# Kernel optimization log

Hardware: AMD Instinct MI355X
Metric: run time of the kernel (lower is better)

## Reference

```python
"""Hybrid decoder trunk: DEPTH pre-RMSNorm residual layers, each a single mixer sub-layer with two parallel token mixers
(native sparse attention and forgetting attention) on the same normalised input, Griffin-style sigmoid-gated merge,
one output projection, plain residual add, final RMSNorm.

Inputs:  x (BATCH, SEQ, D_MODEL) float32 plus per-layer stacked parameters (leading axis DEPTH).
Output:  (BATCH, SEQ, D_MODEL).
"""
import jax, jax.numpy as jnp
from jax import lax
import numpy as np

D_MODEL = 1024
BATCH = 32
SEQ = 2048
DEPTH = 4

HEAD_DIM = 64
NSA_HEADS = 16
NSA_GROUPS = 2
NSA_HPG = NSA_HEADS // NSA_GROUPS
NSA_WIDTH = NSA_HEADS * HEAD_DIM
CMP_BLOCK = 32
CMP_STRIDE = 16
CMP_HIDDEN = 2 * HEAD_DIM
SEL_BLOCK = 64
SEL_TOPK = 8
WINDOW = 512
SEL_Q_BLOCK = 64
FOX_HEADS = 16
FOX_WIDTH = FOX_HEADS * HEAD_DIM
Q_BLOCK = 128
ROPE_THETA = 10000.0
RMS_EPS = 1e-6
NEG_INF = -1e30
FORCED_SCORE = 1e4

SPLITS = (
    NSA_WIDTH,
    3 * 2 * NSA_GROUPS * HEAD_DIM,
    3 * NSA_HEADS,
    NSA_WIDTH,
    FOX_WIDTH,
    FOX_WIDTH,
    FOX_WIDTH,
    FOX_HEADS,
    FOX_WIDTH,
    2 * D_MODEL,
)
IN_COLS = sum(SPLITS)


def rms_norm(x, g):
    xf = x.astype(jnp.float32)
    y = xf * lax.rsqrt(jnp.mean(xf * xf, axis=-1, keepdims=True) + RMS_EPS)
    return (y * g.astype(jnp.float32)).astype(x.dtype)


def rope_tables(T, dtype):
    inv = ROPE_THETA ** (-jnp.arange(0, HEAD_DIM, 2, dtype=jnp.float32) / HEAD_DIM)
    ang = jnp.arange(T, dtype=jnp.float32)[:, None] * inv[None, :]
    return jnp.cos(ang).astype(dtype), jnp.sin(ang).astype(dtype)


def rope(x, cos, sin):
    d2 = HEAD_DIM // 2
    shape = (1, x.shape[1]) + (1,) * (x.ndim - 3) + (d2,)
    c, s = cos.reshape(shape), sin.reshape(shape)
    x1, x2 = x[..., :d2], x[..., d2:]
    return jnp.concatenate([x1 * c - x2 * s, x2 * c + x1 * s], axis=-1)


def masked_softmax(s, mask):
    p = jax.nn.softmax(jnp.where(mask, s, NEG_INF), axis=-1)
    return jnp.where(mask, p, 0.0)


def compress(k, pe, w1, w2):
    T = k.shape[1]
    n_cmp = (T - CMP_BLOCK) // CMP_STRIDE + 1
    idx = np.arange(n_cmp)[:, None] * CMP_STRIDE + np.arange(CMP_BLOCK)[None, :]
    blk = k[:, idx] + pe[None, None, :, None, :]
    hid = jax.nn.silu(jnp.einsum('bnlgd,ldh->bngh', blk, w1.reshape(CMP_BLOCK, HEAD_DIM, CMP_HIDDEN)))
    return jnp.einsum('bngh,hd->bngd', hid, w2)


def nsa_mixer(q, kv, gate_logits, pe_k, w1_k, w2_k, pe_v, w1_v, w2_v, cos, sin):
    B, T = q.shape[0], q.shape[1]
    G, HPG, D = NSA_GROUPS, NSA_HPG, HEAD_DIM
    scale = D ** -0.5
    q = q.reshape(B, T, NSA_HEADS, D)
    kv = kv.reshape(B, T, 6, G, D)
    k_c, v_c, k_s, v_s, k_w, v_w = [kv[:, :, i] for i in range(6)]
    t = jnp.arange(T)

    k_cmp = compress(k_c, pe_k, w1_k, w2_k)
    v_cmp = compress(v_c, pe_v, w1_v, w2_v)
    n_cmp = k_cmp.shape[1]
    qg = q.reshape(B, T, G, HPG, D)
    s_cmp = jnp.einsum('btghd,bngd->bghtn', qg, k_cmp).astype(jnp.float32) * scale
    blk_end = jnp.arange(n_cmp) * CMP_STRIDE + CMP_BLOCK - 1
    cmp_mask = blk_end[None, :] <= t[:, None]
    p_cmp = masked_softmax(s_cmp, cmp_mask)
    o_cmp = jnp.einsum('bghtn,bngd->btghd', p_cmp.astype(v_cmp.dtype), v_cmp)

    n_sel = T // SEL_BLOCK
    ci = np.arange(n_cmp)[:, None] * CMP_STRIDE
    sj = np.arange(n_sel)[None, :] * SEL_BLOCK
    overlap = jnp.asarray(((ci < sj + SEL_BLOCK) & (ci + CMP_BLOCK > sj)).astype(np.float32))
    imp = jnp.einsum('bghtn,nj->bgtj', p_cmp, overlap)
    sel_ids = jnp.arange(n_sel)
    cur = t // SEL_BLOCK
    forced = (sel_ids[None, :] == 0) | (sel_ids[None, :] == cur[:, None]) | (sel_ids[None, :] == cur[:, None] - 1)
    valid = sel_ids[None, :] * SEL_BLOCK <= t[:, None]
    score = jnp.where(forced, FORCED_SCORE, jnp.where(valid, imp, -1.0))
    k_top = min(SEL_TOPK, n_sel)
    _, sel_idx = lax.top_k(score, k_top)

    qr = rope(q, cos, sin).reshape(B, T, G, HPG, D)
    kb = rope(k_s, cos, sin).reshape(B, n_sel, SEL_BLOCK, G, D).transpose(0, 3, 1, 2, 4)
    vb = v_s.reshape(B, n_sel, SEL_BLOCK, G, D).transpose(0, 3, 1, 2, 4)
    n_qs = T // SEL_Q_BLOCK
    q_chunks = jnp.moveaxis(qr.reshape(B, n_qs, SEL_Q_BLOCK, G, HPG, D), 1, 0)
    idx_chunks = jnp.moveaxis(sel_idx.reshape(B, G, n_qs, SEL_Q_BLOCK, k_top), 2, 0)
    t_chunks = t.reshape(n_qs, SEL_Q_BLOCK)
    bi = jnp.arange(B)[:, None, None, None]
    gi = jnp.arange(G)[None, :, None, None]

    def sel_step(args):
        qc, ic, tc = args
        kg = kb[bi, gi, ic]
        vg = vb[bi, gi, ic]
        s = jnp.einsum('bqghd,bgqnld->bghqnl', qc, kg).astype(jnp.float32) * scale
        tok = ic[..., None] * SEL_BLOCK + jnp.arange(SEL_BLOCK)
        mask = (tok <= tc[None, None, :, None, None])[:, :, None]
        p = masked_softmax(s.reshape(B, G, HPG, SEL_Q_BLOCK, k_top * SEL_BLOCK),
                           mask.reshape(B, G, 1, SEL_Q_BLOCK, k_top * SEL_BLOCK))
        p = p.reshape(B, G, HPG, SEL_Q_BLOCK, k_top, SEL_BLOCK)
        return jnp.einsum('bghqnl,bgqnld->bqghd', p.astype(vg.dtype), vg)

    o_slc = lax.map(sel_step, (q_chunks, idx_chunks, t_chunks))
    o_slc = jnp.moveaxis(o_slc, 0, 1).reshape(B, T, G, HPG, D)

    kwp = jnp.pad(rope(k_w, cos, sin), ((0, 0), (WINDOW, 0), (0, 0), (0, 0)))
    vwp = jnp.pad(v_w, ((0, 0), (WINDOW, 0), (0, 0), (0, 0)))
    n_qw = T // Q_BLOCK
    qw_chunks = jnp.moveaxis(qr.reshape(B, n_qw, Q_BLOCK, G, HPG, D), 1, 0)
    starts = jnp.arange(n_qw, dtype=jnp.int32) * Q_BLOCK

    def win_step(args):
        qc, s0 = args
        kc = lax.dynamic_slice_in_dim(kwp, s0, WINDOW + Q_BLOCK, axis=1)
        vc = lax.dynamic_slice_in_dim(vwp, s0, WINDOW + Q_BLOCK, axis=1)
        tq = s0 + jnp.arange(Q_BLOCK)
        sk = s0 - WINDOW + jnp.arange(WINDOW + Q_BLOCK)
        mask = (sk[None, :] <= tq[:, None]) & (sk[None, :] > tq[:, None] - WINDOW) & (sk[None, :] >= 0)
        s = jnp.einsum('bqghd,bkgd->bghqk', qc, kc).astype(jnp.float32) * scale
        p = masked_softmax(s, mask)
        return jnp.einsum('bghqk,bkgd->bqghd', p.astype(vc.dtype), vc)

    o_win = lax.map(win_step, (qw_chunks, starts))
    o_win = jnp.moveaxis(o_win, 0, 1).reshape(B, T, G, HPG, D)

    g = jax.nn.sigmoid(gate_logits).reshape(B, T, 3, G, HPG)[..., None]
    o = g[:, :, 0] * o_cmp + g[:, :, 1] * o_slc + g[:, :, 2] * o_win
    return o.reshape(B, T, NSA_WIDTH)


def fox_mixer(q, k, v, f_logits, b_f):
    B, T = q.shape[0], q.shape[1]
    H, D = FOX_HEADS, HEAD_DIM
    scale = D ** -0.5
    q = q.reshape(B, T, H, D)
    k = k.reshape(B, T, H, D)
    v = v.reshape(B, T, H, D)
    log_f = jax.nn.log_sigmoid(f_logits.astype(jnp.float32) + b_f.astype(jnp.float32))
    F = jnp.cumsum(log_f, axis=1).transpose(0, 2, 1)
    n_q = T // Q_BLOCK
    q_chunks = jnp.moveaxis(q.reshape(B, n_q, Q_BLOCK, H, D), 1, 0)
    F_chunks = jnp.moveaxis(F.reshape(B, H, n_q, Q_BLOCK), 2, 0)
    starts = jnp.arange(n_q, dtype=jnp.int32) * Q_BLOCK
    key_pos = jnp.arange(T)

    def fox_step(args):
        qc, Fq, s0 = args
        s = jnp.einsum('bqhd,bkhd->bhqk', qc, k).astype(jnp.float32) * scale
        s = s + Fq[..., None] - F[:, :, None, :]
        mask = key_pos[None, :] <= (s0 + jnp.arange(Q_BLOCK))[:, None]
        p = masked_softmax(s, mask)
        return jnp.einsum('bhqk,bkhd->bqhd', p.astype(v.dtype), v)

    o = lax.map(fox_step, (q_chunks, F_chunks, starts))
    return jnp.moveaxis(o, 0, 1).reshape(B, T, FOX_WIDTH)


def setup_inputs(seed: int = 0) -> dict:
    key = jax.random.key(seed)
    ks = jax.random.split(key, 14)
    f32 = jnp.float32

    def nrm(k, shape, scale):
        return jax.random.normal(k, shape, f32) * scale

    return {
        'x': nrm(ks[0], (BATCH, SEQ, D_MODEL), 1.0),
        'norm_g': 1.0 + nrm(ks[1], (DEPTH, D_MODEL), 0.01),
        'w_in': nrm(ks[2], (DEPTH, D_MODEL, IN_COLS), D_MODEL ** -0.5),
        'b_forget': jax.random.uniform(ks[3], (DEPTH, FOX_HEADS), f32, 1.0, 5.0),
        'cmp_pe_k': nrm(ks[4], (DEPTH, CMP_BLOCK, HEAD_DIM), 0.1),
        'cmp_w1_k': nrm(ks[5], (DEPTH, CMP_BLOCK * HEAD_DIM, CMP_HIDDEN), (CMP_BLOCK * HEAD_DIM) ** -0.5),
        'cmp_w2_k': nrm(ks[6], (DEPTH, CMP_HIDDEN, HEAD_DIM), CMP_HIDDEN ** -0.5),
        'cmp_pe_v': nrm(ks[7], (DEPTH, CMP_BLOCK, HEAD_DIM), 0.1),
        'cmp_w1_v': nrm(ks[8], (DEPTH, CMP_BLOCK * HEAD_DIM, CMP_HIDDEN), (CMP_BLOCK * HEAD_DIM) ** -0.5),
        'cmp_w2_v': nrm(ks[9], (DEPTH, CMP_HIDDEN, HEAD_DIM), CMP_HIDDEN ** -0.5),
        'w_proj_nsa': nrm(ks[10], (DEPTH, NSA_WIDTH, D_MODEL), NSA_WIDTH ** -0.5),
        'w_proj_fox': nrm(ks[11], (DEPTH, FOX_WIDTH, D_MODEL), FOX_WIDTH ** -0.5),
        'w_out': nrm(ks[12], (DEPTH, D_MODEL, D_MODEL), D_MODEL ** -0.5),
        'final_g': 1.0 + nrm(ks[13], (D_MODEL,), 0.01),
    }


def reference(x, norm_g, w_in, b_forget, cmp_pe_k, cmp_w1_k, cmp_w2_k, cmp_pe_v, cmp_w1_v, cmp_w2_v,
              w_proj_nsa, w_proj_fox, w_out, final_g):
    T = x.shape[1]
    cos, sin = rope_tables(T, x.dtype)
    split_at = np.cumsum(SPLITS)[:-1].tolist()
    for l in range(DEPTH):
        h = rms_norm(x, norm_g[l])
        proj = jnp.einsum('btd,dc->btc', h, w_in[l])
        q_a, kv_a, g_a, z_a, q_b, k_b, v_b, f_b, z_b, merge = jnp.split(proj, split_at, axis=-1)
        y_a = nsa_mixer(q_a, kv_a, g_a, cmp_pe_k[l], cmp_w1_k[l], cmp_w2_k[l],
                        cmp_pe_v[l], cmp_w1_v[l], cmp_w2_v[l], cos, sin) * jax.nn.silu(z_a)
        y_b = fox_mixer(q_b, k_b, v_b, f_b, b_forget[l]) * jax.nn.silu(z_b)
        r_a, r_b = jnp.split(merge, 2, axis=-1)
        merged = (jax.nn.sigmoid(r_a) * jnp.einsum('btc,cd->btd', y_a, w_proj_nsa[l])
                  + jax.nn.sigmoid(r_b) * jnp.einsum('btc,cd->btd', y_b, w_proj_fox[l]))
        x = x + jnp.einsum('btd,de->bte', merged, w_out[l])
    return rms_norm(x, final_g)
```

## Files before the change

### kernel.hip

```cpp
#include <hip/hip_runtime.h>
#include <hip/hip_cooperative_groups.h>
#include <cstdio>
namespace cg = cooperative_groups;

typedef __attribute__((ext_vector_type(8))) __bf16 bf16x8;
typedef __attribute__((ext_vector_type(16))) float f32x16;
typedef __attribute__((ext_vector_type(4))) float f32x4;
typedef __attribute__((ext_vector_type(2))) float f32x2;
typedef unsigned short u16;

#define TSEQ 2048
#define DM 1024
#define INC 9024
#define INCP 9216
#define C_QA 0
#define C_KV 1024
#define C_GA 1792
#define C_ZA 1840
#define C_QB 2864
#define C_KB 3888
#define C_VB 4912
#define C_QR 4912
#define C_FB 5936
#define C_ZB 5952
// ... 161 lines not shown
      uint2 o;
      o.x = pk2(v[j].x * rstd * gv[j].x, v[j].y * rstd * gv[j].y);
      o.y = pk2(v[j].z * rstd * gv[j].z, v[j].w * rstd * gv[j].w);
      *(uint2*)(hdst + (size_t)row * DM + lane * 4 + 256 * j) = o;
    }
  }
}

__device__ void final_norm_phase(float* __restrict__ x, const float* __restrict__ g, int row0, int nrows) {
  const int tid = opaque_tid();
  const int lane = tid & 63;
  const int gw = blockIdx.x * 8 + (tid >> 6), nw = gridDim.x * 8;
  float4 gv[4];
#pragma unroll
  for (int j = 0; j < 4; j++) gv[j] = *(const float4*)(g + lane * 4 + 256 * j);
  for (int row = gw; row < nrows; row += nw) {
    float* xr = x + (size_t)(row0 + row) * DM;
    float4 v[4];
    float ss = 0.f;
#pragma unroll
    for (int j = 0; j < 4; j++) {
      v[j] = *(const float4*)(xr + lane * 4 + 256 * j);
      ss += v[j].x * v[j].x + v[j].y * v[j].y + v[j].z * v[j].z + v[j].w * v[j].w;
    }
#pragma unroll
    for (int o = 32; o >= 1; o >>= 1) ss += __shfl_xor(ss, o);
    float rstd = rsqrtf(ss * (1.f / DM) + 1e-6f);
#pragma unroll
    for (int j = 0; j < 4; j++) {
      float4 o;
      o.x = v[j].x * rstd * gv[j].x; o.y = v[j].y * rstd * gv[j].y;
      o.z = v[j].z * rstd * gv[j].z; o.w = v[j].w * rstd * gv[j].w;
      *(float4*)(xr + lane * 4 + 256 * j) = o;
    }
  }
}

struct ARow {
  const u16* p; int ld;
  __device__ __forceinline__ const u16* operator()(int row, int k) const { return p + (size_t)row * ld + k; }
};
struct ACmp {
  const u16* p;
  __device__ __forceinline__ const u16* operator()(int row, int k) const {
    int t = 16 * row + (k >> 6); t = t > (TSEQ - 1) ? (TSEQ - 1) : t;
    return p + (size_t)t * INC + (k & 63);
  }
};

template <class AF>
__device__ __forceinline__ void gemm_mainloop(AF af, const u16* __restrict__ Bt, int ldb, int K, char* smem,
                                              f32x16 (&acc)[2][2], const int tid) {
  const int lane = tid & 63, r = lane & 31, h = lane >> 5, w = tid >> 6;
  const int wm = w >> 1, wn = w & 1;
  const int lrow = tid >> 3, lch = tid & 7;
  uint4 ra[4], rb[4];
  const int nk = K >> 6;
#pragma unroll
  for (int j = 0; j < 4; j++) {
    int row = lrow + 32 * j;
    ra[j] = *(const uint4*)af(row, lch * 8);
    rb[j] = *(const uint4*)(Bt + (size_t)row * ldb + lch * 8);
  }
#pragma unroll
  for (int j = 0; j < 4; j++) {
    int row = lrow + 32 * j;
    int off = row * 128 + ((lch ^ ((row >> 1) & 7)) << 4);
    *(uint4*)(smem + off) = ra[j];
    *(uint4*)(smem + 16384 + off) = rb[j];
  }
  __syncthreads();
  for (int it = 0; it < nk; it++) {
    const bool more = (it + 1) < nk;
    if (more) {
      const int k0 = (it + 1) * 64;
#pragma unroll
      for (int j = 0; j < 4; j++) {
        int row = lrow + 32 * j;
        ra[j] = *(const uint4*)af(row, k0 + lch * 8);
        rb[j] = *(const uint4*)(Bt + (size_t)row * ldb + k0 + lch * 8);
      }
    }
    const char* sa = smem + (it & 1) * 32768;
    const char* sb = sa + 16384;
#pragma unroll
    for (int kk = 0; kk < 4; kk++) {
      bf16x8 a[2], b[2];
#pragma unroll
      for (int mi = 0; mi < 2; mi++) {
        int row = wm * 64 + mi * 32 + r;
        a[mi] = ldfrag(sa + row * 128 + (((kk * 2 + h) ^ ((row >> 1) & 7)) << 4));
      }
#pragma unroll
      for (int ni = 0; ni < 2; ni++) {
        int row = wn * 64 + ni * 32 + r;
        b[ni] = ldfrag(sb + row * 128 + (((kk * 2 + h) ^ ((row >> 1) & 7)) << 4));
      }
#pragma unroll
      for (int mi = 0; mi < 2; mi++)
#pragma unroll
        for (int ni = 0; ni < 2; ni++) acc[mi][ni] = mfma32(a[mi], b[ni], acc[mi][ni]);
    }
    if (more) {
      char* sd = smem + ((it + 1) & 1) * 32768;
#pragma unroll
      for (int j = 0; j < 4; j++) {
        int row = lrow + 32 * j;
        int off = row * 128 + ((lch ^ ((row >> 1) & 7)) << 4);
        *(uint4*)(sd + off) = ra[j];
        *(uint4*)(sd + 16384 + off) = rb[j];
      }
    }
    __syncthreads();
  }
}

__device__ __forceinline__ void zero_acc(f32x16 (&acc)[2][2]) {
#pragma unroll
  for (int a = 0; a < 2; a++)
#pragma unroll
    for (int b = 0; b < 2; b++)
#pragma unroll
      for (int i = 0; i < 16; i++) acc[a][b][i] = 0.f;
}

typedef __attribute__((ext_vector_type(8))) short s16x8;
#define G_TILE_B 32768
#define G_STAGE_B 65536
__device__ __forceinline__ int g_lds_byte(int r, int c) {
  int st = (r >> 4) * 2 + (c >> 5), ob = (r & 15) * 64 + (c & 31) * 2;
  return st * 1024 + (ob ^ (((ob >> 9) & 1) << 5));
}
__device__ __forceinline__ void g_stage_rc(int b, int& R, int& C) {
  int st = b >> 10, sb = b & 1023, swz = sb ^ (((sb >> 9) & 1) << 5);
  R = (st >> 1) * 16 + swz / 64;
  C = (st & 1) * 32 + (swz % 64) / 2;
}
#define G_WAIT_V0() asm volatile("s_waitcnt vmcnt(0)" ::: "memory")

struct GTile { int pm, pn; };
__device__ __forceinline__ bool g_next(int i, int G, int c, int nM, int nN, GTile& u) {
  const int nwg = nM * nN;
  const int L = i * G + c;
  if (L >= nwg) return false;
  int wgid = L;
  { const int q = nwg / 8, r = nwg % 8, xcd = wgid % 8, off = wgid / 8; wgid = (xcd < r ? xcd * (q + 1) : r * (q + 1) + (xcd - r) * q) + off; }
  const int nig = 8 * nN, gid = wgid / nig, fm = gid * 8, gsz = (nM - fm) < 8 ? (nM - fm) : 8;
  u.pm = fm + ((wgid % nig) % gsz);
  u.pn = (wgid % nig) / gsz;
  return true;
}

__device__ __forceinline__ void g_kloop(const u16* __restrict__ Ab, const u16* __restrict__ Bb, const int K, char* smem,
                                        f32x4 (&acc)[8][4], const int tid) {
  const int wid = tid >> 6, lane = tid & 63, wr = wid >> 2, wc = wid & 3, fr = lane & 15, fq = lane >> 4;
  int sR0, sC0, sR1, sC1, sR2, sC2, sR3, sC3;
  g_stage_rc(wid * 1024 + 0 * 8192 + lane * 16, sR0, sC0);
  g_stage_rc(wid * 1024 + 1 * 8192 + lane * 16, sR1, sC1);
  g_stage_rc(wid * 1024 + 2 * 8192 + lane * 16, sR2, sC2);
  g_stage_rc(wid * 1024 + 3 * 8192 + lane * 16, sR3, sC3);
  const long o0 = (long)sR0 * K + sC0, o1 = (long)sR1 * K + sC1, o2 = (long)sR2 * K + sC2, o3 = (long)sR3 * K + sC3;
#define G_STAGE(buf, kt)                                                                                              \
  {                                                                                                                  \
    char* sa_ = smem + (buf) * G_STAGE_B + wid * 1024;                                                               \
    char* sb_ = sa_ + G_TILE_B;                                                                                      \
    const u16* ga_ = Ab + (kt) * 64;                                                                                 \
    const u16* gb_ = Bb + (kt) * 64;                                                                                 \
    __builtin_amdgcn_global_load_lds((const unsigned*)(ga_ + o0), (unsigned*)(sa_), 16, 0, 0);                       \
    __builtin_amdgcn_global_load_lds((const unsigned*)(gb_ + o0), (unsigned*)(sb_), 16, 0, 0);                       \
    __builtin_amdgcn_global_load_lds((const unsigned*)(ga_ + o1), (unsigned*)(sa_ + 8192), 16, 0, 0);                \
    __builtin_amdgcn_global_load_lds((const unsigned*)(gb_ + o1), (unsigned*)(sb_ + 8192), 16, 0, 0);                \
    __builtin_amdgcn_global_load_lds((const unsigned*)(ga_ + o2), (unsigned*)(sa_ + 16384), 16, 0, 0);               \
    __builtin_amdgcn_global_load_lds((const unsigned*)(gb_ + o2), (unsigned*)(sb_ + 16384), 16, 0, 0);               \
    __builtin_amdgcn_global_load_lds((const unsigned*)(ga_ + o3), (unsigned*)(sa_ + 24576), 16, 0, 0);               \
    __builtin_amdgcn_global_load_lds((const unsigned*)(gb_ + o3), (unsigned*)(sb_ + 24576), 16, 0, 0);               \
  }
  const int nt = K >> 6;
  G_STAGE(0, 0);
  G_WAIT_V0();
  __syncthreads();
  for (int t = 0; t < nt; ++t) {
    const int cur = t & 1;
    if (t + 1 < nt) G_STAGE(cur ^ 1, t + 1);
    const char* sa = smem + cur * G_STAGE_B;
    const char* sb = sa + G_TILE_B;
#pragma unroll
    for (int ks = 0; ks < 2; ++ks) {
      s16x8 At[8], Bf[4];
#pragma unroll
      for (int m = 0; m < 8; ++m) At[m] = *(const s16x8*)(sa + g_lds_byte(wr * 128 + m * 16 + fr, ks * 32 + fq * 8));
#pragma unroll
      for (int n = 0; n < 4; ++n) Bf[n] = *(const s16x8*)(sb + g_lds_byte(wc * 64 + n * 16 + fr, ks * 32 + fq * 8));
#pragma unroll
      for (int m = 0; m < 8; ++m)
#pragma unroll
        for (int n = 0; n < 4; ++n)
          acc[m][n] = __builtin_amdgcn_mfma_f32_16x16x32_bf16(__builtin_bit_cast(bf16x8, Bf[n]), __builtin_bit_cast(bf16x8, At[m]), acc[m][n], 0, 0, 0);
      __builtin_amdgcn_sched_barrier(0);
    }
    G_WAIT_V0();
    __syncthreads();
  }
}

__device__ __forceinline__ void g_zero(f32x4 (&acc)[8][4]) {
#pragma unroll
  for (int m = 0; m < 8; m++)
#pragma unroll
    for (int n = 0; n < 4; n++) acc[m][n] = (f32x4){0.f, 0.f, 0.f, 0.f};
}
__device__ __forceinline__ uint2 pk4(f32x4 v) { return make_uint2(pk2(v[0], v[1]), pk2(v[2], v[3])); }

__device__ __forceinline__ void wave_store_rows(char* wsm, u16* gbase, const size_t ld, const f32x4 (&acc)[8][4], const int lane) {
  const int fr = lane & 15, fq = lane >> 4;
#pragma unroll
  for (int m = 0; m < 8; m++)
#pragma unroll
    for (int n = 0; n < 4; n++) {
      const int row = m * 16 + fr, chunk = n * 2 + (fq >> 1);
      *(uint2*)(wsm + row * 128 + ((chunk ^ (fr & 7)) << 4) + (fq & 1) * 8) = pk4(acc[m][n]);
    }
  const int rr = lane >> 3, ch = lane & 7;
#pragma unroll
  for (int i = 0; i < 16; i++) {
    const int row = i * 8 + rr;
    const uint4 v = *(const uint4*)(wsm + row * 128 + ((ch ^ (row & 7)) << 4));
    typedef __attribute__((ext_vector_type(4))) unsigned u32x4_t;
    __builtin_nontemporal_store(__builtin_bit_cast(u32x4_t, v), (u32x4_t*)(gbase + (size_t)row * ld + ch * 8));
  }
}
__device__ __forceinline__ void wave_store_cols(char* wsm, u16* vt, const int vcol0, const int nh, const int bl, const int t0,
                                                const f32x4 (&acc)[8][4], const int lane) {
  const int fr = lane & 15, fq = lane >> 4;
#pragma unroll
  for (int m = 0; m < 8; m++)
#pragma unroll
    for (int n = 0; n < 4; n++)
#pragma unroll
      for (int j = 0; j < 4; j++) {
        const int d = n * 16 + fq * 4 + j, t = m * 16 + fr;
        *(u16*)(wsm + d * 256 + (((t >> 3) ^ (d & 15)) << 4) + (t & 7) * 2) = f2bf(acc[m][n][j]);
      }
  const int dd = lane >> 4, ch = lane & 15;
#pragma unroll
  for (int i = 0; i < 16; i++) {
    const int d = i * 4 + dd;
    const uint4 v = *(const uint4*)(wsm + d * 256 + ((ch ^ (d & 15)) << 4));
    const int vcol = vcol0 + d;
    *(uint4*)(vt + ((size_t)(bl * nh + (vcol >> 6)) * 64 + (vcol & 63)) * TSEQ + t0 + ch * 8) = v;
  }
}

__device__ void gemm1_phase(const Params& P, int layer, char* smem) {
  const int CT = P.NB * TSEQ;
  const int nM = CT >> 8, nN = INCP >> 8;
  const u16* Bt = P.WinT + (size_t)layer * INCP * DM;
  u16* p_qr = P.qr; u16* p_proj = P.proj;
  asm volatile("" : "+s"(p_qr), "+s"(p_proj));
  for (int i = 0;; i++) {
    GTile u;
    if (!g_next(i, gridDim.x, blockIdx.x, nM, nN, u)) break;
    const int tid = opaque_tid(), wid = tid >> 6, lane = tid & 63, wr = wid >> 2, wc = wid & 3, fr = lane & 15, fq = lane >> 4;
    f32x4 acc[8][4];
    g_zero(acc);
    g_kloop(P.h + (size_t)(u.pm * 256) * DM, Bt + (size_t)(u.pn * 256) * DM, DM, smem, acc, tid);
    const int cw = u.pn * 256 + wc * 64;
    const int row0 = u.pm * 256 + wr * 128 + fr;
    char* wsm = smem + wid * 16384;
    const int rowb = u.pm * 256 + wr * 128;
    const bool rope_q = cw < 1024;
    const bool rope_k = (cw >= C_KV + 256 && cw < C_KV + 384) || (cw >= C_KV + 512 && cw < C_KV + 640);
    const bool mixed = (cw == 5888);
    if (cw >= INC) {
    } else if (rope_q || rope_k) {
      if (rope_q) wave_store_rows(wsm, p_proj + (size_t)rowb * INC + cw, INC, acc, lane);
#pragma unroll
      for (int m = 0; m < 8; m++) {
        const int tt = (row0 + m * 16) & (TSEQ - 1);
#pragma unroll
        for (int n = 0; n < 2; n++) {
          const float4 c = *(const float4*)(P.ropec + tt * 32 + n * 16 + fq * 4);
          const float4 sn = *(const float4*)(P.ropes + tt * 32 + n * 16 + fq * 4);
          const f32x4 x1 = acc[m][n], x2 = acc[m][n + 2];
          f32x4 r1, r2;
          r1[0] = x1[0] * c.x - x2[0] * sn.x; r2[0] = x2[0] * c.x + x1[0] * sn.x;
          r1[1] = x1[1] * c.y - x2[1] * sn.y; r2[1] = x2[1] * c.y + x1[1] * sn.y;
          r1[2] = x1[2] * c.z - x2[2] * sn.z; r2[2] = x2[2] * c.z + x1[2] * sn.z;
          r1[3] = x1[3] * c.w - x2[3] * sn.w; r2[3] = x2[3] * c.w + x1[3] * sn.w;
          acc[m][n] = r1; acc[m][n + 2] = r2;
        }
      }
      if (rope_q) wave_store_rows(wsm, p_qr + (size_t)rowb * DM + cw, DM, acc, lane);
      else wave_store_rows(wsm, p_proj + (size_t)rowb * INC + cw, INC, acc, lane);
    } else if (!mixed) {
      wave_store_rows(wsm, p_proj + (size_t)rowb * INC + cw, INC, acc, lane);
    } else {
#pragma unroll
      for (int n = 0; n < 4; n++) {
        const int c0 = cw + n * 16 + fq * 4;
        if (c0 < C_FB) {
#pragma unroll
          for (int m = 0; m < 8; m++) *(uint2*)(p_proj + (size_t)(row0 + m * 16) * INC + c0) = pk4(acc[m][n]);
        } else {
#pragma unroll
          for (int m = 0; m < 8; m++)
            *(float4*)(P.flog + (size_t)(row0 + m * 16) * 16 + (c0 - C_FB)) = make_float4(acc[m][n][0], acc[m][n][1], acc[m][n][2], acc[m][n][3]);
        }
        __builtin_amdgcn_sched_barrier(0);
      }
    }
    __syncthreads();
  }
}

__device__ void gemm2_phase(const Params& P, int layer, char* smem) {
  const int CT = P.NB * TSEQ;
  const int nM = CT >> 8, nN = 4;
  const u16* p_ya = P.ya; const u16* p_yb = P.yb; const u16* p_wa = P.WpaT; const u16* p_wb = P.WpbT;
  for (int i = 0;; i++) {
    GTile u;
    if (!g_next(i, gridDim.x, blockIdx.x, nM, nN, u)) break;
    const int tid = opaque_tid(), wid = tid >> 6, lane = tid & 63, wr = wid >> 2, wc = wid & 3, fr = lane & 15, fq = lane >> 4;
    f32x4 acc[8][4];
    g_zero(acc);
#pragma unroll 1
    for (int pass = 0; pass < 2; pass++) {
      const u16* Ap = (pass ? p_yb : p_ya) + (size_t)(u.pm * 256) * DM;
      const u16* Bp = (pass ? p_wb : p_wa) + (size_t)layer * DM * DM + (size_t)(u.pn * 256) * DM;
      g_kloop(Ap, Bp, DM, smem, acc, tid);
      __builtin_amdgcn_sched_barrier(0);
      if (pass == 0) {
        const int tid1 = opaque_tid(), wid1 = tid1 >> 6, lane1 = tid1 & 63, wr1 = wid1 >> 2, wc1 = wid1 & 3, fr1 = lane1 & 15, fq1 = lane1 >> 4;
        const u16* pp = P.proj + (size_t)(u.pm * 256 + wr1 * 128 + fr1) * INC + u.pn * 256 + wc1 * 64 + fq1 * 4;
#pragma unroll
        for (int m = 0; m < 8; m++) {
#pragma unroll
          for (int n = 0; n < 4; n++) {
            const uint2 ra = *(const uint2*)(pp + (size_t)(m * 16) * INC + C_RA + n * 16);
            const uint2 rb = *(const uint2*)(pp + (size_t)(m * 16) * INC + C_RB + n * 16);
            acc[m][n][0] *= (1.f + __expf(-bflo(rb.x))) / (1.f + __expf(-bflo(ra.x)));
            acc[m][n][1] *= (1.f + __expf(-bfhi(rb.x))) / (1.f + __expf(-bfhi(ra.x)));
            acc[m][n][2] *= (1.f + __expf(-bflo(rb.y))) / (1.f + __expf(-bflo(ra.y)));
            acc[m][n][3] *= (1.f + __expf(-bfhi(rb.y))) / (1.f + __expf(-bfhi(ra.y)));
          }
          __builtin_amdgcn_sched_barrier(0);
        }
      }
    }
    {
      const int tid2 = opaque_tid(), wid2 = tid2 >> 6, lane2 = tid2 & 63, wr2 = wid2 >> 2, wc2 = wid2 & 3, fr2 = lane2 & 15, fq2 = lane2 >> 4;
      const u16* pp = P.proj + (size_t)(u.pm * 256 + wr2 * 128 + fr2) * INC + u.pn * 256 + wc2 * 64 + fq2 * 4;
#pragma unroll
      for (int m = 0; m < 8; m++) {
#pragma unroll
        for (int n = 0; n < 4; n++) {
          const uint2 rb = *(const uint2*)(pp + (size_t)(m * 16) * INC + C_RB + n * 16);
          acc[m][n][0] *= sigmoidf_(bflo(rb.x)); acc[m][n][1] *= sigmoidf_(bfhi(rb.x));
          acc[m][n][2] *= sigmoidf_(bflo(rb.y)); acc[m][n][3] *= sigmoidf_(bfhi(rb.y));
        }
        __builtin_amdgcn_sched_barrier(0);
      }
      wave_store_rows(smem + wid2 * 16384, P.h + (size_t)(u.pm * 256 + wr2 * 128) * DM + u.pn * 256 + wc2 * 64, DM, acc, lane2);
    }
    __syncthreads();
  }
}

__device__ void gemm3_phase(const Params& P, int layer, int chunk, char* smem) {
  const int CT = P.NB * TSEQ;
  const int nM = CT >> 8, nN = 4;
  const float* xs = (layer == 0 ? P.x_in : P.out) + (size_t)chunk * CT * DM;
  float* xd = P.out + (size_t)chunk * CT * DM;
  for (int i = 0;; i++) {
    GTile u;
    if (!g_next(i, gridDim.x, blockIdx.x, nM, nN, u)) break;
    const int tid = opaque_tid(), wid = tid >> 6, lane = tid & 63, wr = wid >> 2, wc = wid & 3, fr = lane & 15, fq = lane >> 4;
    f32x4 acc[8][4];
    g_zero(acc);
    g_kloop(P.h + (size_t)(u.pm * 256) * DM, P.WoT + (size_t)layer * DM * DM + (size_t)(u.pn * 256) * DM, DM, smem, acc, tid);
    const size_t off = (size_t)(u.pm * 256 + wr * 128 + fr) * DM + u.pn * 256 + wc * 64 + fq * 4;
#pragma unroll
    for (int m = 0; m < 8; m++) {
#pragma unroll
      for (int n = 0; n < 4; n++) {
        const float4 xo = *(const float4*)(xs + off + (size_t)(m * 16) * DM + n * 16);
        *(float4*)(xd + off + (size_t)(m * 16) * DM + n * 16) =
            make_float4(xo.x + acc[m][n][0], xo.y + acc[m][n][1], xo.z + acc[m][n][2], xo.w + acc[m][n][3]);
      }
      __builtin_amdgcn_sched_barrier(0);
    }
  }
}

__device__ __forceinline__ void compress_item(const Params& P, const int layer, const int it, char* smem_all, const int tid_all) {
  const int half = tid_all >> 8, tid = tid_all & 255;
  char* smem = smem_all + half * 65536;
  const int lane = tid & 63, r = lane & 31, h = lane >> 5, w = tid >> 6;
  const int wm = w >> 1, wn = w & 1;
  const int unit = it * 2 + half;
  const int bl = unit >> 2, g = (unit >> 1) & 1, kv = unit & 1;
  f32x16 acc[2][2];
  zero_acc(acc);
  ACmp af{P.proj + (size_t)bl * TSEQ * INC + C_KV + kv * 128 + g * 64};
  gemm_mainloop(af, P.W1T + (size_t)(layer * 2 + kv) * 128 * 2048, 2048, 2048, smem, acc, tid);
  const float* bp = P.bias1p + (size_t)((layer * 2 + kv) * 8) * 128;
#pragma unroll
  for (int ni = 0; ni < 2; ni++) {
    int hc = wn * 64 + ni * 32 + r;
    float b1 = 0.f;
#pragma unroll
    for (int q = 0; q < 8; q++) b1 += bp[q * 128 + hc];
#pragma unroll
    for (int mi = 0; mi < 2; mi++)
#pragma unroll
      for (int i = 0; i < 16; i++) {
        int n = wm * 64 + mi * 32 + 8 * (i >> 2) + 4 * h + (i & 3);
        float v = siluf_(acc[mi][ni][i] + b1);
        *(u16*)(smem + n * 256 + (((hc >> 3) ^ (n & 15)) << 4) + (hc & 7) * 2) = f2bf(v);
      }
  }
  __syncthreads();
  const u16* w2t = P.W2T + (size_t)(layer * 2 + kv) * 64 * 128;
  f32x16 o2[2];
#pragma unroll
  for (int dt = 0; dt < 2; dt++)
#pragma unroll
    for (int i = 0; i < 16; i++) o2[dt][i] = 0.f;
#pragma unroll
  for (int kk = 0; kk < 8; kk++) {
    int n = w * 32 + r;
    bf16x8 a = ldfrag(smem + n * 256 + (((kk * 2 + h) ^ (n & 15)) << 4));
#pragma unroll
    for (int dt = 0; dt < 2; dt++) {
      bf16x8 b = ldfrag(w2t + (size_t)(dt * 32 + r) * 128 + kk * 16 + h * 8);
      o2[dt] = mfma32(a, b, o2[dt]);
    }
  }
#pragma unroll
  for (int dt = 0; dt < 2; dt++) {
    int d = dt * 32 + r;
    if (kv == 0) {
#pragma unroll
      for (int i = 0; i < 16; i++) {
        int n = w * 32 + 8 * (i >> 2) + 4 * h + (i & 3);
        P.kcmp[((size_t)(bl * 2 + g) * 128 + n) * 64 + d] = f2bf(o2[dt][i]);
      }
    } else {
#pragma unroll
      for (int gq = 0; gq < 4; gq++) {
        int n0 = w * 32 + 8 * gq + 4 * h;
        uint2 o;
        o.x = pk2(o2[dt][gq * 4 + 0], o2[dt][gq * 4 + 1]);
        o.y = pk2(o2[dt][gq * 4 + 2], o2[dt][gq * 4 + 3]);
        *(uint2*)(P.vcmpt + ((size_t)(bl * 2 + g) * 64 + d) * 128 + n0) = o;
      }
    }
  }
  __syncthreads();
}

__device__ void pb_phase(const Params& P, int layer, char* smem_all) {
  const int tid_all = opaque_tid();
  const int lane = tid_all & 63;
  const int nScan = P.NB * 2;
  for (int it = blockIdx.x; it < nScan; it += gridDim.x) {
    {
      const int sidx = it * 8 + (tid_all >> 6);
      const int bl = sidx >> 4, hh = sidx & 15;
      const float bf = P.b_forget[layer * 16 + hh];
      const float* fl = P.flog + ((size_t)bl * TSEQ + lane * 32) * 16 + hh;
      float loc = 0.f;
#pragma unroll 8
      for (int j = 0; j < 32; j++) {
        float x = fl[j * 16] + bf;
        float ls = (x >= 0.f) ? -log1pf(__expf(-x)) : (x - log1pf(__expf(x)));
        loc += ls;
      }
      float incl = loc;
#pragma unroll
      for (int o = 1; o < 64; o <<= 1) {
        float v = __shfl_up(incl, o);
        if (lane >= o) incl += v;
      }
      float run = incl - loc;
      float* fo = P.F2 + ((size_t)bl * 16 + hh) * TSEQ + lane * 32;
#pragma unroll 8
      for (int j = 0; j < 32; j++) {
        float x = fl[j * 16] + bf;
        float ls = (x >= 0.f) ? -log1pf(__expf(-x)) : (x - log1pf(__expf(x)));
        run += ls;
        fo[j] = -8.0f * run;
      }
    }
  }
}

__device__ void pc1_phase(const Params& P, char* smem) {
  const int tid = opaque_tid(),  lane = tid & 63, r = lane & 31, h = lane >> 5, w = tid >> 6;
  const int nItems = P.NB * 2 * 8;
  const float c1 = 0.125f * LOG2E;
  for (int it = blockIdx.x; it < nItems; it += gridDim.x) {
    const int qt = it & 7, g = (it >> 3) & 1, bl = it >> 4;
    __syncthreads();
#pragma unroll
    for (int j = 0; j < 2; j++) {
      int c = tid + 512 * j;
      {
        int n = c >> 3, ch = c & 7;
        uint4 v = *(const uint4*)(P.kcmp + ((size_t)(bl * 2 + g) * 128 + n) * 64 + ch * 8);
        *(uint4*)(smem + n * 128 + ((ch ^ ((n >> 1) & 7)) << 4)) = v;
      }
      {
        int d = c >> 4, ch = c & 15;
        uint4 v = *(const uint4*)(P.vcmpt + ((size_t)(bl * 2 + g) * 64 + d) * 128 + ch * 8);
        int sw = d & 31;
        *(uint2*)(smem + 16384 + d * 256 + (((2 * ch) ^ sw) << 3)) = make_uint2(v.x, v.y);
        *(uint2*)(smem + 16384 + d * 256 + (((2 * ch + 1) ^ sw) << 3)) = make_uint2(v.z, v.w);
      }
    }
    __syncthreads();
    const int qw_lo = qt * 256 + w * 32;
    const int qtok = qw_lo + r;
    const size_t rowg = (size_t)bl * TSEQ + qtok;
    const int tq = qtok - 31 - 64 * h;
    float sumacc[16], lastacc[16];
#pragma unroll
    for (int s = 0; s < 16; s++) { sumacc[s] = 0.f; lastacc[s] = 0.f; }
#pragma unroll 1
    for (int hh = 0; hh < 8; hh++) {
      const int head = g * 8 + hh;
      bf16x8 qf[4];
#pragma unroll
      for (int kk = 0; kk < 4; kk++) qf[kk] = ldfrag(P.proj + rowg * INC + C_QA + head * 64 + kk * 16 + h * 8);
      f32x16 s[4];
#pragma unroll
      for (int nt = 0; nt < 4; nt++) {
#pragma unroll
        for (int i = 0; i < 16; i++) s[nt][i] = 0.f;
#pragma unroll
        for (int kk = 0; kk < 4; kk++) {
          int row = nt * 32 + r;
          bf16x8 a = ldfrag(smem + row * 128 + (((kk * 2 + h) ^ ((row >> 1) & 7)) << 4));
          s[nt] = mfma32(a, qf[kk], s[nt]);
        }
        __builtin_amdgcn_sched_barrier(0);
      }
      float mx = -3.0e38f;
#pragma unroll
      for (int nt = 0; nt < 4; nt++)
#pragma unroll
        for (int i = 0; i < 16; i++) {
          bool ok = (16 * (nt * 32 + 8 * (i >> 2) + (i & 3))) <= tq;
          float v = ok ? s[nt][i] * c1 : -3.0e38f;
          s[nt][i] = v;
          mx = fmaxf(mx, v);
        }
      mx = fmaxf(mx, __shfl_xor(mx, 32));
      const bool anyv = mx > -1.0e37f;
      float mref = anyv ? mx : 0.f;
      float l = 0.f;
#pragma unroll
      for (int nt = 0; nt < 4; nt++)
#pragma unroll
        for (int i = 0; i < 16; i++) {
          float p = __builtin_amdgcn_exp2f(s[nt][i] - mref);
          s[nt][i] = p;
          l += p;
        }
      l += __shfl_xor(l, 32);
      const float inv = (anyv && l > 0.f) ? 1.f / l : 0.f;
#pragma unroll
      for (int nt = 0; nt < 4; nt++)
#pragma unroll
        for (int i = 0; i < 16; i++) s[nt][i] *= inv;
#pragma unroll
      for (int nt = 0; nt < 4; nt++)
#pragma unroll
        for (int gq = 0; gq < 4; gq++) {
          sumacc[nt * 4 + gq] += (s[nt][gq * 4] + s[nt][gq * 4 + 1]) + (s[nt][gq * 4 + 2] + s[nt][gq * 4 + 3]);
          lastacc[nt * 4 + gq] += s[nt][gq * 4 + 3];
        }
      uint4 pbv[8];
#pragma unroll
      for (int ks = 0; ks < 8; ks++) {
        const int nt = ks >> 1, hb = (ks & 1) * 8;
        pbv[ks].x = pk2(s[nt][hb + 0], s[nt][hb + 1]); pbv[ks].y = pk2(s[nt][hb + 2], s[nt][hb + 3]);
        pbv[ks].z = pk2(s[nt][hb + 4], s[nt][hb + 5]); pbv[ks].w = pk2(s[nt][hb + 6], s[nt][hb + 7]);
      }
      const float g0 = sigmoidf_(bf2f(P.proj[rowg * INC + C_GA + head]));
#pragma unroll
      for (int dt = 0; dt < 2; dt++) {
        f32x16 o;
#pragma unroll
        for (int i = 0; i < 16; i++) o[i] = 0.f;
        const int d = dt * 32 + r, sw = d & 31;
#pragma unroll
        for (int ks = 0; ks < 8; ks++) {
          uint2 lo = *(const uint2*)(smem + 16384 + d * 256 + (((ks * 4 + h) ^ sw) << 3));
          uint2 hi = *(const uint2*)(smem + 16384 + d * 256 + (((ks * 4 + 2 + h) ^ sw) << 3));
          uint4 au = make_uint4(lo.x, lo.y, hi.x, hi.y);
          o = mfma32(__builtin_bit_cast(bf16x8, au), __builtin_bit_cast(bf16x8, pbv[ks]), o);
        }
#pragma unroll
        for (int gq = 0; gq < 4; gq++) {
          int d0 = dt * 32 + 8 * gq + 4 * h;
          uint2 ov;
          ov.x = pk2(o[gq * 4 + 0] * g0, o[gq * 4 + 1] * g0);
          ov.y = pk2(o[gq * 4 + 2] * g0, o[gq * 4 + 3] * g0);
          *(uint2*)(P.ya + rowg * DM + head * 64 + d0) = ov;
        }
        __builtin_amdgcn_sched_barrier(0);
      }
    }
    float sc[16];
#pragma unroll
    for (int s = 0; s < 16; s++) {
      float prev = (s == 0) ? 0.f : lastacc[s - 1];
      float sendv = h ? prev : lastacc[s];
      float recv = __shfl_xor(sendv, 32);
      float imp = sumacc[s] + recv;
      int j = (s >> 2) * 8 + (s & 3) * 2 + h;
      int cur = qtok >> 6;
      bool forced = (j == 0) || (j == cur) || (j == cur - 1);
      bool valid = j <= cur;
      sc[s] = forced ? 1.0e4f : (valid ? imp : -1.0f);
    }
    unsigned mask = 0u;
#pragma unroll 1
    for (int rd = 0; rd < 8; rd++) {
      float best = -2.0f; int bj = 0;
#pragma unroll
      for (int s = 0; s < 16; s++) {
        int j = (s >> 2) * 8 + (s & 3) * 2 + h;
        if (sc[s] > best) { best = sc[s]; bj = j; }
      }
      float ob = __shfl_xor(best, 32);
      int oj = __shfl_xor(bj, 32);
      bool mine = (best > ob) || (best == ob && bj < oj);
      int wj = mine ? bj : oj;
      mask |= 1u << wj;
#pragma unroll
      for (int s = 0; s < 16; s++) {
        int j = (s >> 2) * 8 + (s & 3) * 2 + h;
        if (j == wj) sc[s] = -3.0f;
      }
    }
// ... 354 lines not shown
```

Measured before the change: 16.69 ms.

## Prefetch next GEMM tile across tiles and parallelize forget-gate scan per block

The GEMM k-loop now issues the first-stage loads for the next output tile (or the next pass in the two-pass projection) during the last k-iteration of the current tile. This hides the pipeline fill latency between persistent-loop tiles. To make room, the epilogue scratch moves past the first stage buffer and wave_store_rows works in two halves. The forget-gate cumulative scan is also restructured: one block per (batch, head) with a cross-wave prefix via shared memory and float4 stores, instead of one wave per sequence with serial 32-element loops. The risk is LDS aliasing, since the prefetched stage buffer must not overlap the epilogue scratch.

```diff
diff --git a/kernel.hip b/kernel.hip
--- a/kernel.hip
+++ b/kernel.hip
@@ -337,7 +337,8 @@
 }
 
 __device__ __forceinline__ void g_kloop(const u16* __restrict__ Ab, const u16* __restrict__ Bb, const int K, char* smem,
-                                        f32x4 (&acc)[8][4], const int tid) {
+                                        f32x4 (&acc)[8][4], const int tid, const bool pre, const u16* __restrict__ nA,
+                                        const u16* __restrict__ nB, const bool has_next) {
   const int wid = tid >> 6, lane = tid & 63, wr = wid >> 2, wc = wid & 3, fr = lane & 15, fq = lane >> 4;
   int sR0, sC0, sR1, sC1, sR2, sC2, sR3, sC3;
   g_stage_rc(wid * 1024 + 0 * 8192 + lane * 16, sR0, sC0);
@@ -361,12 +362,26 @@
     __builtin_amdgcn_global_load_lds((const unsigned*)(gb_ + o3), (unsigned*)(sb_ + 24576), 16, 0, 0);               \
   }
   const int nt = K >> 6;
-  G_STAGE(0, 0);
-  G_WAIT_V0();
-  __syncthreads();
+  if (!pre) {
+    G_STAGE(0, 0);
+    G_WAIT_V0();
+    __syncthreads();
+  }
   for (int t = 0; t < nt; ++t) {
     const int cur = t & 1;
-    if (t + 1 < nt) G_STAGE(cur ^ 1, t + 1);
+    if (t + 1 < nt) G_STAGE(cur ^ 1, t + 1)
+    else if (has_next) {
+      char* sa_ = smem + wid * 1024;
+      char* sb_ = sa_ + G_TILE_B;
+      __builtin_amdgcn_global_load_lds((const unsigned*)(nA + o0), (unsigned*)(sa_), 16, 0, 0);
+      __builtin_amdgcn_global_load_lds((const unsigned*)(nB + o0), (unsigned*)(sb_), 16, 0, 0);
+      __builtin_amdgcn_global_load_lds((const unsigned*)(nA + o1), (unsigned*)(sa_ + 8192), 16, 0, 0);
+      __builtin_amdgcn_global_load_lds((const unsigned*)(nB + o1), (unsigned*)(sb_ + 8192), 16, 0, 0);
+      __builtin_amdgcn_global_load_lds((const unsigned*)(nA + o2), (unsigned*)(sa_ + 16384), 16, 0, 0);
+      __builtin_amdgcn_global_load_lds((const unsigned*)(nB + o2), (unsigned*)(sb_ + 16384), 16, 0, 0);
+      __builtin_amdgcn_global_load_lds((const unsigned*)(nA + o3), (unsigned*)(sa_ + 24576), 16, 0, 0);
+      __builtin_amdgcn_global_load_lds((const unsigned*)(nB + o3), (unsigned*)(sb_ + 24576), 16, 0, 0);
+    }
     const char* sa = smem + cur * G_STAGE_B;
     const char* sb = sa + G_TILE_B;
 #pragma unroll
@@ -398,20 +413,23 @@
 
 __device__ __forceinline__ void wave_store_rows(char* wsm, u16* gbase, const size_t ld, const f32x4 (&acc)[8][4], const int lane) {
   const int fr = lane & 15, fq = lane >> 4;
-#pragma unroll
-  for (int m = 0; m < 8; m++)
-#pragma unroll
-    for (int n = 0; n < 4; n++) {
-      const int row = m * 16 + fr, chunk = n * 2 + (fq >> 1);
-      *(uint2*)(wsm + row * 128 + ((chunk ^ (fr & 7)) << 4) + (fq & 1) * 8) = pk4(acc[m][n]);
-    }
   const int rr = lane >> 3, ch = lane & 7;
-#pragma unroll
-  for (int i = 0; i < 16; i++) {
-    const int row = i * 8 + rr;
-    const uint4 v = *(const uint4*)(wsm + row * 128 + ((ch ^ (row & 7)) << 4));
-    typedef __attribute__((ext_vector_type(4))) unsigned u32x4_t;
-    __builtin_nontemporal_store(__builtin_bit_cast(u32x4_t, v), (u32x4_t*)(gbase + (size_t)row * ld + ch * 8));
+  typedef __attribute__((ext_vector_type(4))) unsigned u32x4_t;
+#pragma unroll
+  for (int hf = 0; hf < 2; hf++) {
+#pragma unroll
+    for (int m = 0; m < 4; m++)
+#pragma unroll
+      for (int n = 0; n < 4; n++) {
+        const int row = m * 16 + fr, chunk = n * 2 + (fq >> 1);
+        *(uint2*)(wsm + row * 128 + ((chunk ^ (fr & 7)) << 4) + (fq & 1) * 8) = pk4(acc[hf * 4 + m][n]);
+      }
+#pragma unroll
+    for (int i = 0; i < 8; i++) {
+      const int row = i * 8 + rr;
+      const uint4 v = *(const uint4*)(wsm + row * 128 + ((ch ^ (row & 7)) << 4));
+      __builtin_nontemporal_store(__builtin_bit_cast(u32x4_t, v), (u32x4_t*)(gbase + (size_t)(hf * 64 + row) * ld + ch * 8));
+    }
   }
 }
 __device__ __forceinline__ void wave_store_cols(char* wsm, u16* vt, const int vcol0, const int nh, const int bl, const int t0,
@@ -443,15 +461,17 @@
   u16* p_qr = P.qr; u16* p_proj = P.proj;
   asm volatile("" : "+s"(p_qr), "+s"(p_proj));
   for (int i = 0;; i++) {
-    GTile u;
+    GTile u, un;
     if (!g_next(i, gridDim.x, blockIdx.x, nM, nN, u)) break;
+    const bool hn = g_next(i + 1, gridDim.x, blockIdx.x, nM, nN, un);
     const int tid = opaque_tid(), wid = tid >> 6, lane = tid & 63, wr = wid >> 2, wc = wid & 3, fr = lane & 15, fq = lane >> 4;
     f32x4 acc[8][4];
     g_zero(acc);
-    g_kloop(P.h + (size_t)(u.pm * 256) * DM, Bt + (size_t)(u.pn * 256) * DM, DM, smem, acc, tid);
+    g_kloop(P.h + (size_t)(u.pm * 256) * DM, Bt + (size_t)(u.pn * 256) * DM, DM, smem, acc, tid, i > 0,
+            P.h + (size_t)(un.pm * 256) * DM, Bt + (size_t)(un.pn * 256) * DM, hn);
     const int cw = u.pn * 256 + wc * 64;
     const int row0 = u.pm * 256 + wr * 128 + fr;
-    char* wsm = smem + wid * 16384;
+    char* wsm = smem + G_STAGE_B + wid * 8192;
     const int rowb = u.pm * 256 + wr * 128;
     const bool rope_q = cw < 1024;
     const bool rope_k = (cw >= C_KV + 256 && cw < C_KV + 384) || (cw >= C_KV + 512 && cw < C_KV + 640);
@@ -503,8 +523,9 @@
   const int nM = CT >> 8, nN = 4;
   const u16* p_ya = P.ya; const u16* p_yb = P.yb; const u16* p_wa = P.WpaT; const u16* p_wb = P.WpbT;
   for (int i = 0;; i++) {
-    GTile u;
+    GTile u, un;
     if (!g_next(i, gridDim.x, blockIdx.x, nM, nN, u)) break;
+    const bool hn = g_next(i + 1, gridDim.x, blockIdx.x, nM, nN, un);
     const int tid = opaque_tid(), wid = tid >> 6, lane = tid & 63, wr = wid >> 2, wc = wid & 3, fr = lane & 15, fq = lane >> 4;
     f32x4 acc[8][4];
     g_zero(acc);
@@ -512,7 +533,9 @@
     for (int pass = 0; pass < 2; pass++) {
       const u16* Ap = (pass ? p_yb : p_ya) + (size_t)(u.pm * 256) * DM;
       const u16* Bp = (pass ? p_wb : p_wa) + (size_t)layer * DM * DM + (size_t)(u.pn * 256) * DM;
-      g_kloop(Ap, Bp, DM, smem, acc, tid);
+      const u16* nAp = pass ? (p_ya + (size_t)(un.pm * 256) * DM) : (p_yb + (size_t)(u.pm * 256) * DM);
+      const u16* nBp = pass ? (p_wa + (size_t)layer * DM * DM + (size_t)(un.pn * 256) * DM) : (p_wb + (size_t)layer * DM * DM + (size_t)(u.pn * 256) * DM);
+      g_kloop(Ap, Bp, DM, smem, acc, tid, (i > 0) || (pass > 0), nAp, nBp, pass ? hn : true);
       __builtin_amdgcn_sched_barrier(0);
       if (pass == 0) {
         const int tid1 = opaque_tid(), wid1 = tid1 >> 6, lane1 = tid1 & 63, wr1 = wid1 >> 2, wc1 = wid1 & 3, fr1 = lane1 & 15, fq1 = lane1 >> 4;
@@ -545,7 +568,7 @@
         }
         __builtin_amdgcn_sched_barrier(0);
       }
-      wave_store_rows(smem + wid2 * 16384, P.h + (size_t)(u.pm * 256 + wr2 * 128) * DM + u.pn * 256 + wc2 * 64, DM, acc, lane2);
+      wave_store_rows(smem + G_STAGE_B + wid2 * 8192, P.h + (size_t)(u.pm * 256 + wr2 * 128) * DM + u.pn * 256 + wc2 * 64, DM, acc, lane2);
     }
     __syncthreads();
   }
@@ -557,12 +580,14 @@
   const float* xs = (layer == 0 ? P.x_in : P.out) + (size_t)chunk * CT * DM;
   float* xd = P.out + (size_t)chunk * CT * DM;
   for (int i = 0;; i++) {
-    GTile u;
+    GTile u, un;
     if (!g_next(i, gridDim.x, blockIdx.x, nM, nN, u)) break;
+    const bool hn = g_next(i + 1, gridDim.x, blockIdx.x, nM, nN, un);
     const int tid = opaque_tid(), wid = tid >> 6, lane = tid & 63, wr = wid >> 2, wc = wid & 3, fr = lane & 15, fq = lane >> 4;
     f32x4 acc[8][4];
     g_zero(acc);
-    g_kloop(P.h + (size_t)(u.pm * 256) * DM, P.WoT + (size_t)layer * DM * DM + (size_t)(u.pn * 256) * DM, DM, smem, acc, tid);
+    g_kloop(P.h + (size_t)(u.pm * 256) * DM, P.WoT + (size_t)layer * DM * DM + (size_t)(u.pn * 256) * DM, DM, smem, acc, tid, i > 0,
+            P.h + (size_t)(un.pm * 256) * DM, P.WoT + (size_t)layer * DM * DM + (size_t)(un.pn * 256) * DM, hn);
     const size_t off = (size_t)(u.pm * 256 + wr * 128 + fr) * DM + u.pn * 256 + wc * 64 + fq * 4;
 #pragma unroll
     for (int m = 0; m < 8; m++) {
@@ -645,38 +670,40 @@
 }
 
 __device__ void pb_phase(const Params& P, int layer, char* smem_all) {
-  const int tid_all = opaque_tid();
-  const int lane = tid_all & 63;
-  const int nScan = P.NB * 2;
+  const int tid = opaque_tid();
+  const int lane = tid & 63, w = tid >> 6;
+  float* wsum = (float*)smem_all;
+  const int nScan = P.NB * 16;
   for (int it = blockIdx.x; it < nScan; it += gridDim.x) {
-    {
-      const int sidx = it * 8 + (tid_all >> 6);
-      const int bl = sidx >> 4, hh = sidx & 15;
-      const float bf = P.b_forget[layer * 16 + hh];
-      const float* fl = P.flog + ((size_t)bl * TSEQ + lane * 32) * 16 + hh;
-      float loc = 0.f;
-#pragma unroll 8
-      for (int j = 0; j < 32; j++) {
-        float x = fl[j * 16] + bf;
-        float ls = (x >= 0.f) ? -log1pf(__expf(-x)) : (x - log1pf(__expf(x)));
-        loc += ls;
-      }
-      float incl = loc;
-#pragma unroll
-      for (int o = 1; o < 64; o <<= 1) {
-        float v = __shfl_up(incl, o);
-        if (lane >= o) incl += v;
-      }
-      float run = incl - loc;
-      float* fo = P.F2 + ((size_t)bl * 16 + hh) * TSEQ + lane * 32;
-#pragma unroll 8
-      for (int j = 0; j < 32; j++) {
-        float x = fl[j * 16] + bf;
-        float ls = (x >= 0.f) ? -log1pf(__expf(-x)) : (x - log1pf(__expf(x)));
-        run += ls;
-        fo[j] = -8.0f * run;
-      }
-    }
+    const int bl = it >> 4, hh = it & 15;
+    const float bf = P.b_forget[layer * 16 + hh];
+    const float* fl = P.flog + ((size_t)bl * TSEQ + tid * 4) * 16 + hh;
+    float ls[4];
+#pragma unroll
+    for (int j = 0; j < 4; j++) {
+      const float x = fl[j * 16] + bf;
+      ls[j] = (x >= 0.f) ? -log1pf(__expf(-x)) : (x - log1pf(__expf(x)));
+    }
+    const float loc = (ls[0] + ls[1]) + (ls[2] + ls[3]);
+    float incl = loc;
+#pragma unroll
+    for (int o = 1; o < 64; o <<= 1) {
+      const float v = __shfl_up(incl, o);
+      if (lane >= o) incl += v;
+    }
+    __syncthreads();
+    if (lane == 63) wsum[w] = incl;
+    __syncthreads();
+    float base = 0.f;
+#pragma unroll
+    for (int q = 0; q < 8; q++) base += (q < w) ? wsum[q] : 0.f;
+    float run = base + incl - loc;
+    float4 o4;
+    run += ls[0]; o4.x = -8.0f * run;
+    run += ls[1]; o4.y = -8.0f * run;
+    run += ls[2]; o4.z = -8.0f * run;
+    run += ls[3]; o4.w = -8.0f * run;
+    *(float4*)(P.F2 + ((size_t)bl * 16 + hh) * TSEQ + tid * 4) = o4;
   }
 }
 
```

Result: faster. 16.26 ms (-2.6%).
